# Optimization experiments

Hardware: AMD Instinct MI355X
Metric: run time of the kernel (lower is better)

## Reference

```python
"""One inference step of a hybrid diffusion / flow-matching backbone (DEPTH layers, shared weights).

Every layer: adaLN-modulated sandwich-normed parallel-head-group token mixer
(MLA attention | chunked spatial-gating MLP | short gated conv, one combined input
projection, one output projection) followed by an adaLN-modulated sandwich-normed
squared-ReLU MLP.

Inputs:
  x_prompt    (BATCH, SEQ, D_MODEL)                  context tokens of new requests
  x_sample    (DEC_BATCH, DEC_SEQ, D_MODEL)          noisy latent tokens (grid, GRID_W columns)
  cache_ckv   (DEC_BATCH, DEPTH, PAST_LEN, KV_LORA)  cached normalised MLA latent of context
  cache_krope (DEC_BATCH, DEPTH, PAST_LEN, QK_ROPE)  cached (unrotated) decoupled rope key of context
  c           (DEC_BATCH, D_MODEL)                   conditioning vector of latent requests
  c_ctx       (D_MODEL,)                             learned constant conditioning of context tokens
  + per-layer weights stacked along a leading DEPTH axis.
Output tuple:
  (y_prompt  (BATCH, SEQ, D_MODEL),
   y_sample  (DEC_BATCH, DEC_SEQ, D_MODEL),
   new_ckv   (BATCH, DEPTH, SEQ, KV_LORA),
   new_krope (BATCH, DEPTH, SEQ, QK_ROPE))
"""
import math
import jax, jax.numpy as jnp
from jax import lax

D_MODEL = 1024
BATCH = 32
SEQ = 256
DEPTH = 4
DEC_BATCH = 4
DEC_SEQ = 1024
PAST_LEN = 512

GRID_W = 64
N_HEADS_A = 4
QK_NOPE = 128
QK_ROPE = 64
V_HEAD = 128
Q_LORA = 384
KV_LORA = 256
WIDTH_A = N_HEADS_A * V_HEAD
ROPE_THETA = 10000.0
WIDTH_B = 256
N_HEADS_B = 4
HEAD_B = WIDTH_B // N_HEADS_B
CHUNK = 128
WIDTH_C = 256
CONV_W = 3
D_FF = 4 * D_MODEL
MIX_WIDTH = WIDTH_A + WIDTH_B + WIDTH_C
IN_SPLITS = (Q_LORA, KV_LORA, QK_ROPE, WIDTH_B, WIDTH_B, WIDTH_C, WIDTH_C, WIDTH_C)
IN_COLS = Q_LORA + KV_LORA + QK_ROPE + 2 * WIDTH_B + 3 * WIDTH_C
N_MOD = 6
EPS = 1e-6


def rmsnorm(x, g):
    xf = x.astype(jnp.float32)
    y = xf * lax.rsqrt(jnp.mean(xf * xf, axis=-1, keepdims=True) + EPS)
    return (y * g.astype(jnp.float32)).astype(x.dtype)


def axial_rope_tables(n_tokens):
    """cos/sin of shape (N, 2, QK_ROPE//4): axis 0 = grid row, axis 1 = grid column."""
    rows = n_tokens // GRID_W
    row = jnp.repeat(jnp.arange(rows, dtype=jnp.float32), GRID_W)
    col = jnp.tile(jnp.arange(GRID_W, dtype=jnp.float32), rows)
    nf = QK_ROPE // 4
    inv = ROPE_THETA ** (-jnp.arange(nf, dtype=jnp.float32) / nf)
    ang = jnp.stack([row[:, None] * inv, col[:, None] * inv], axis=1)
    return jnp.cos(ang), jnp.sin(ang)


def apply_axial_rope(x, cos, sin):
    """x (..., N, QK_ROPE); first half of dims rotated by row, second half by column."""
    xs = x.astype(jnp.float32).reshape(x.shape[:-1] + (2, 2, QK_ROPE // 4))
    x1, x2 = xs[..., 0, :], xs[..., 1, :]
    out = jnp.stack([x1 * cos - x2 * sin, x1 * sin + x2 * cos], axis=-2)
    return out.reshape(x.shape).astype(x.dtype)


def split_projection(z):
    idx, acc = [], 0
    for s in IN_SPLITS[:-1]:
        acc += s
        idx.append(acc)
    return jnp.split(z, idx, axis=-1)


def modulation(cond, w_ada, b_ada):
    """cond (B, D) -> six (B, 1, D) tensors: shift/scale/gate for mixer and for MLP."""
    m = jax.nn.silu(cond) @ w_ada + b_ada
    return jnp.split(m[:, None, :], N_MOD, axis=-1)


def mla_queries(q_c, g_q, w_uq):
    q = jnp.einsum('bnr,rhd->bhnd', rmsnorm(q_c, g_q), w_uq)
    return q[..., :QK_NOPE], q[..., QK_NOPE:]


def mla_keys_values(ckv, w_ukv):
    kv = jnp.einsum('blr,rhd->bhld', ckv, w_ukv)
    return kv[..., :QK_NOPE], kv[..., QK_NOPE:]


def mla_attend(q_nope, q_rope, k_nope, k_rope, v):
    b, _, n, _ = q_nope.shape
    scale = 1.0 / math.sqrt(QK_NOPE + QK_ROPE)
    s = (jnp.einsum('bhnd,bhld->bhnl', q_nope, k_nope)
         + jnp.einsum('bhnd,bld->bhnl', q_rope, k_rope)) * scale
    p = jax.nn.softmax(s.astype(jnp.float32), axis=-1).astype(v.dtype)
    o = jnp.einsum('bhnl,bhld->bnhd', p, v)
    return o.reshape(b, n, WIDTH_A)


def chunk_gmlp(u, v, g_v, w_s, b_s):
    """u * (W_s v + b) with W_s (N_HEADS_B, CHUNK, CHUNK) mixing positions inside each 128-chunk."""
    b, n, _ = v.shape
    vn = rmsnorm(v, g_v).reshape(b, n // CHUNK, CHUNK, N_HEADS_B, HEAD_B)
    mixed = jnp.einsum('hpq,bcqhd->bcphd', w_s, vn) + b_s.T[None, None, :, :, None]
    return u * mixed.reshape(b, n, WIDTH_B)


def short_conv(bg, cg, hh, w_conv):
    """B * centred depthwise width-3 conv(C * h)."""
    n = hh.shape[1]
    z = cg * hh
    pad = CONV_W // 2
    zp = jnp.pad(z, ((0, 0), (pad, pad), (0, 0)))
    y = zp[:, 0:n] * w_conv[0]
    for k in range(1, CONV_W):
        y = y + zp[:, k:k + n] * w_conv[k]
    return bg * y


def trunk_layer(x, cond, ctx_ckv, ctx_krope, rope,
                w_ada, b_ada, g_pre_mix, w_in, g_q, w_uq, g_kv, w_ukv,
                g_v, w_s, b_s, w_conv, w_out, g_post_mix,
                g_pre_ffn, w_ff1, w_ff2, g_post_ffn):
    """Context mode when ctx_ckv is None (no position, attend to self only);
    latent mode otherwise (axial rope, one softmax over cached context keys + latent keys)."""
    sh1, sc1, ga1, sh2, sc2, ga2 = modulation(cond, w_ada, b_ada)
    h = rmsnorm(x, g_pre_mix) * (1.0 + sc1) + sh1
    q_c, ckv_raw, kr, u, v, bg, cg, hh = split_projection(h @ w_in)
    u = jax.nn.gelu(u)
    v = jax.nn.gelu(v)
    ckv = rmsnorm(ckv_raw, g_kv)
    q_nope, q_rope = mla_queries(q_c, g_q, w_uq)
    k_nope, v_a = mla_keys_values(ckv, w_ukv)
    if ctx_ckv is None:
        o_a = mla_attend(q_nope, q_rope, k_nope, kr, v_a)
    else:
        cos, sin = rope
        q_rope = apply_axial_rope(q_rope, cos, sin)
        kr_lat = apply_axial_rope(kr, cos, sin)
        kc_nope, vc = mla_keys_values(ctx_ckv, w_ukv)
        o_a = mla_attend(q_nope, q_rope,
                         jnp.concatenate([kc_nope, k_nope], axis=2),
                         jnp.concatenate([ctx_krope, kr_lat], axis=1),
                         jnp.concatenate([vc, v_a], axis=2))
    o_b = chunk_gmlp(u, v, g_v, w_s, b_s)
    o_c = short_conv(bg, cg, hh, w_conv)
    mix = jnp.concatenate([o_a, o_b, o_c], axis=-1) @ w_out
    x = x + ga1 * rmsnorm(mix, g_post_mix)
    h2 = rmsnorm(x, g_pre_ffn) * (1.0 + sc2) + sh2
    f = jnp.square(jax.nn.relu(h2 @ w_ff1)) @ w_ff2
    x = x + ga2 * rmsnorm(f, g_post_ffn)
    return x, ckv, kr


def setup_inputs(seed: int = 0) -> dict:
    key = jax.random.key(seed)
    ks = jax.random.split(key, 24)
    f32 = jnp.float32

    def nrm(k, shape, scale):
        return jax.random.normal(k, shape, f32) * scale

    def gain(k, shape):
        return 1.0 + 0.02 * jax.random.normal(k, shape, f32)

    return {
        "x_prompt": nrm(ks[0], (BATCH, SEQ, D_MODEL), 1.0),
        "x_sample": nrm(ks[1], (DEC_BATCH, DEC_SEQ, D_MODEL), 1.0),
        "cache_ckv": nrm(ks[2], (DEC_BATCH, DEPTH, PAST_LEN, KV_LORA), 1.0),
        "cache_krope": nrm(ks[3], (DEC_BATCH, DEPTH, PAST_LEN, QK_ROPE), 1.0),
        "c": nrm(ks[4], (DEC_BATCH, D_MODEL), 1.0),
        "c_ctx": nrm(ks[5], (D_MODEL,), 1.0),
        "w_ada": nrm(ks[6], (DEPTH, D_MODEL, N_MOD * D_MODEL), 0.5 * D_MODEL ** -0.5),
        "b_ada": nrm(ks[7], (DEPTH, N_MOD * D_MODEL), 0.02),
        "g_pre_mix": gain(ks[8], (DEPTH, D_MODEL)),
        "w_in": nrm(ks[9], (DEPTH, D_MODEL, IN_COLS), D_MODEL ** -0.5),
        "g_q": gain(ks[10], (DEPTH, Q_LORA)),
        "w_uq": nrm(ks[11], (DEPTH, Q_LORA, N_HEADS_A, QK_NOPE + QK_ROPE), Q_LORA ** -0.5),
        "g_kv": gain(ks[12], (DEPTH, KV_LORA)),
        "w_ukv": nrm(ks[13], (DEPTH, KV_LORA, N_HEADS_A, QK_NOPE + V_HEAD), KV_LORA ** -0.5),
        "g_v": gain(ks[14], (DEPTH, WIDTH_B)),
        "w_s": nrm(ks[15], (DEPTH, N_HEADS_B, CHUNK, CHUNK), CHUNK ** -0.5),
        "b_s": 1.0 + nrm(ks[16], (DEPTH, N_HEADS_B, CHUNK), 0.02),
        "w_conv": nrm(ks[17], (DEPTH, CONV_W, WIDTH_C), CONV_W ** -0.5),
        "w_out": nrm(ks[18], (DEPTH, MIX_WIDTH, D_MODEL), MIX_WIDTH ** -0.5),
        "g_post_mix": gain(ks[19], (DEPTH, D_MODEL)),
        "g_pre_ffn": gain(ks[20], (DEPTH, D_MODEL)),
        "w_ff1": nrm(ks[21], (DEPTH, D_MODEL, D_FF), D_MODEL ** -0.5),
        "w_ff2": nrm(ks[22], (DEPTH, D_FF, D_MODEL), D_FF ** -0.5),
        "g_post_ffn": gain(ks[23], (DEPTH, D_MODEL)),
    }


def reference(x_prompt, x_sample, cache_ckv, cache_krope, c, c_ctx,
              w_ada, b_ada, g_pre_mix, w_in, g_q, w_uq, g_kv, w_ukv,
              g_v, w_s, b_s, w_conv, w_out, g_post_mix,
              g_pre_ffn, w_ff1, w_ff2, g_post_ffn):
    rope = axial_rope_tables(x_sample.shape[1])
    cond_ctx = c_ctx[None, :]
    xp, xs = x_prompt, x_sample
    ckv_list, kr_list = [], []
    for l in range(DEPTH):
        layer_w = (w_ada[l], b_ada[l], g_pre_mix[l], w_in[l], g_q[l], w_uq[l], g_kv[l], w_ukv[l],
                   g_v[l], w_s[l], b_s[l], w_conv[l], w_out[l], g_post_mix[l],
                   g_pre_ffn[l], w_ff1[l], w_ff2[l], g_post_ffn[l])
        xp, ckv_l, kr_l = trunk_layer(xp, cond_ctx, None, None, None, *layer_w)
        ckv_list.append(ckv_l)
        kr_list.append(kr_l)
        xs, _, _ = trunk_layer(xs, c, cache_ckv[:, l], cache_krope[:, l], rope, *layer_w)
    new_ckv = jnp.stack(ckv_list, axis=1)
    new_krope = jnp.stack(kr_list, axis=1)
    return (xp, xs, new_ckv, new_krope)
```

## Files before the change

kernel.hip:

```cpp
#include <hip/hip_runtime.h>
#include <hip/hip_cooperative_groups.h>
#include <cstdio>
namespace cg = cooperative_groups;

#ifndef MK_PER_PHASE
#define MK_PER_PHASE 0
#endif

#ifndef PROBE_DUP
#define PROBE_DUP -1
#endif
#define LAS __attribute__((address_space(3)))
typedef unsigned short bf16;
typedef short bf16x8 __attribute__((ext_vector_type(8)));
typedef float f32x2 __attribute__((ext_vector_type(2)));
typedef float f32x4 __attribute__((ext_vector_type(4)));
typedef float f32x16 __attribute__((ext_vector_type(16)));
typedef unsigned u32x2 __attribute__((ext_vector_type(2)));
typedef unsigned u32x4 __attribute__((ext_vector_type(4)));

constexpr int DM = 1024, NTOK_P = 8192, NTOK_S = 4096, NTOK = 12288, NROWKV = 14336;
constexpr int DEPTH = 4, INC = 1984, DFF = 4096;
constexpr int ZQ = 0, ZCKV = 384, ZKR = 640, ZU = 704, ZV = 960, ZBG = 1216, ZCG = 1472, ZHH = 1728;
constexpr float EPS = 1e-6f;
// ... 226 lines not shown
        const int row0 = u.pm * 256 + wr * 64 + fr, col0 = u.pn * 256 + wc * 32 + 8 * fq;
#pragma unroll
        for (int ai = 0; ai < 2; ++ai)
#pragma unroll
            for (int m = 0; m < 4; ++m) { bf16* rowp = O + (size_t)(row0 + ai * 128 + m * 16) * ldc + col0;
#pragma unroll
                for (int bj = 0; bj < 2; ++bj) { f32x4 v0 = acc[ai][bj][m][0], v1 = acc[ai][bj][m][1];
                    if (col0 + bj * 128 >= ncols) continue;
                    if (ACT) {
#pragma unroll
                    for (int j = 0; j < 4; ++j) { const float a = fmaxf(v0[j], 0.f), b = fmaxf(v1[j], 0.f); v0[j] = a * a; v1[j] = b * b; } }
                    u32x4 w; w.x = cvt_pk_bf16(v0[0], v0[1]); w.y = cvt_pk_bf16(v0[2], v0[3]); w.z = cvt_pk_bf16(v1[0], v1[1]); w.w = cvt_pk_bf16(v1[2], v1[3]);
                    *(u32x4*)(rowp + bj * 128) = w; } }
    }
};
struct EpiQ {
    static constexpr bool PERM = false;
    bf16* Q; const float* ropec; const float* ropes;
    __device__ __forceinline__ void operator()(const f32x4 (&acc)[2][2][4][2], const pg8::Unit& u, int wr, int wc, int, int) const {
        const int ln = fresh_lane(), fr = ln & 15, fq = ln >> 4;
        const int row0 = u.pm * 256 + wr * 64 + fr; const bool sample = u.pm >= 32;
#pragma unroll
        for (int bj = 0; bj < 2; ++bj) {
            const int g0 = u.pn * 256 + bj * 128 + wc * 32, within0 = g0 % 192; const bool isrope = within0 >= 128; const int a = (within0 - 128) >> 5;
#pragma unroll
            for (int ai = 0; ai < 2; ++ai)
#pragma unroll
                for (int m = 0; m < 4; ++m) { const int row = row0 + ai * 128 + m * 16;
                    f32x4 x1 = acc[ai][bj][m][0], x2 = acc[ai][bj][m][1];
                    if (sample && isrope) { const int ntok = (row - NTOK_P) & 1023;
                        const f32x4 cs = *(const f32x4*)(ropec + ntok * 32 + a * 16 + 4 * fq), sn = *(const f32x4*)(ropes + ntok * 32 + a * 16 + 4 * fq);
                        const f32x4 o1 = x1 * cs - x2 * sn, o2 = x1 * sn + x2 * cs; x1 = o1; x2 = o2; }
                    x1 = x1 * QSCALE; x2 = x2 * QSCALE;
                    bf16* p = Q + (size_t)row * 768 + g0 + 4 * fq;
                    *(u32x2*)p = pk4(x1); *(u32x2*)(p + 16) = pk4(x2); asm volatile("" ::: "memory"); }
        }
    }
};
struct EpiKV {
    static constexpr bool PERM = false;
    bf16* KN; bf16* VTP; bf16* VTS;
    __device__ __forceinline__ void operator()(const f32x4 (&acc)[2][2][4][2], const pg8::Unit& u, int wr, int wc, int, int) const {
        const int ln = fresh_lane(), fr = ln & 15, fq = ln >> 4;
        const int h = u.pn, pm = u.pm;
        bf16* vt; int keys, keybase;
        if (pm < 32) { vt = VTP + (size_t)((pm * 4 + h) * 128) * 256; keys = 256; keybase = 0; }
        else if (pm < 48) { const int b = (pm - 32) >> 2; vt = VTS + (size_t)((b * 4 + h) * 128) * 1536; keys = 1536; keybase = 512 + ((pm - 32) & 3) * 256; }
        else { const int b = (pm - 48) >> 1; vt = VTS + (size_t)((b * 4 + h) * 128) * 1536; keys = 1536; keybase = ((pm - 48) & 1) * 256; }
#pragma unroll
        for (int ai = 0; ai < 2; ++ai)
#pragma unroll
            for (int m = 0; m < 4; ++m) { const int rloc = wr * 64 + fr + ai * 128 + m * 16;
                bf16* kp = KN + (size_t)(pm * 256 + rloc) * 512 + h * 128 + wc * 32 + 4 * fq;
#pragma unroll
                for (int n = 0; n < 2; ++n) *(u32x2*)(kp + 16 * n) = pk4(acc[ai][0][m][n]);
#pragma unroll
                for (int n = 0; n < 2; ++n) { const f32x4 v = acc[ai][1][m][n]; const u32x2 w = pk4(v);
                    bf16* vp = vt + (size_t)(wc * 32 + 16 * n + 4 * fq) * keys + keybase + rloc;
                    vp[0] = (bf16)(w.x & 0xffffu); vp[keys] = (bf16)(w.x >> 16); vp[2 * keys] = (bf16)(w.y & 0xffffu); vp[3 * keys] = (bf16)(w.y >> 16); }
                asm volatile("" ::: "memory");
            }
    }
};

struct Args {
    const float *x_prompt, *x_sample, *cache_ckv, *cache_krope, *c, *c_ctx, *w_ada, *b_ada, *g_pre_mix, *w_in, *g_q, *w_uq, *g_kv, *w_ukv,
                *g_v, *w_s, *b_s, *w_conv, *w_out, *g_post_mix, *g_pre_ffn, *w_ff1, *w_ff2, *g_post_ffn;
    float* out; unsigned char* ws; int ph_lo, ph_hi;
};

__device__ __forceinline__ void p0_transpose_item(const float* W, int K, int N, bf16* WT, LAS float* scr, int item, int lane) {
    const int nblk = N / 32, kb = item / nblk, nb = item % nblk, k0 = 64 * kb, n0 = 32 * nb;
#pragma unroll 8
    for (int i = 0; i < 32; ++i) { const int kk = 2 * i + (lane >> 5); scr[kk * 33 + (lane & 31)] = W[(size_t)(k0 + kk) * N + n0 + (lane & 31)]; }
    asm volatile("s_waitcnt lgkmcnt(0)" ::: "memory");
    const int c = lane & 7;
#pragma unroll
    for (int j = 0; j < 4; ++j) { const int n = (lane >> 3) + 8 * j; const LAS float* s = scr + (8 * c) * 33 + n;
        u32x4 o; o.x = cvt_pk_bf16(s[0 * 33], s[1 * 33]); o.y = cvt_pk_bf16(s[2 * 33], s[3 * 33]); o.z = cvt_pk_bf16(s[4 * 33], s[5 * 33]); o.w = cvt_pk_bf16(s[6 * 33], s[7 * 33]);
        *(u32x4*)(WT + (size_t)(n0 + n) * K + k0 + 8 * c) = o; }
    asm volatile("s_waitcnt lgkmcnt(0)" ::: "memory");
}

__device__ __forceinline__ void phase_prologue(const Args& A, LAS unsigned char* lds, int wave) {
    const int lane = fresh_lane(), tid = wave * 64 + lane;
    unsigned char* ws = A.ws;
    const int bid = blockIdx.x, G = gridDim.x;
    { const int gt = bid * 512 + tid;
      if (gt < 32768) { const int n = gt >> 5, a = (gt >> 4) & 1, f = gt & 15; const int pos = a == 0 ? (n >> 6) : (n & 63);
          double inv = 1.0; for (int i = 0; i < f; ++i) inv *= 0.5623413251903491;
          double rev = (double)pos * inv * 0.15915494309189535; rev -= floor(rev);
          const float rf = (float)rev;
          ((float*)(ws + WS_ROPE))[gt] = __builtin_amdgcn_cosf(rf); ((float*)(ws + WS_ROPE))[32768 + gt] = __builtin_amdgcn_sinf(rf); } }
    for (int it = bid; it < 192; it += G) {
        const int l = it / 48, cgp = it % 48;
        LAS float* sl = (LAS float*)lds;
        for (int i = tid; i < 5120; i += 512) { const int ci = i >> 10, k = i & 1023; const float v = ci == 0 ? A.c_ctx[k] : A.c[(ci - 1) * 1024 + k]; sl[i] = v / (1.0f + __expf(-v)); }
        __syncthreads();
        float a0[5], a1[5];
#pragma unroll
        for (int ci = 0; ci < 5; ++ci) { a0[ci] = 0.f; a1[ci] = 0.f; }
        const float* wp = A.w_ada + ((size_t)l * 1024 + wave * 128) * 6144 + cgp * 128 + 2 * lane;
#pragma unroll 8
        for (int kk = 0; kk < 128; ++kk) { const f32x2 wv = *(const f32x2*)(wp + (size_t)kk * 6144); const int k = wave * 128 + kk;
#pragma unroll
            for (int ci = 0; ci < 5; ++ci) { const float s = sl[ci * 1024 + k]; a0[ci] += s * wv.x; a1[ci] += s * wv.y; } }
        LAS float* part = (LAS float*)(lds + 32768);
#pragma unroll
        for (int ci = 0; ci < 5; ++ci) { part[(wave * 5 + ci) * 128 + 2 * lane] = a0[ci]; part[(wave * 5 + ci) * 128 + 2 * lane + 1] = a1[ci]; }
        __syncthreads();
        for (int i = tid; i < 640; i += 512) { const int ci = i >> 7, col = i & 127; float s = 0.f;
#pragma unroll
            for (int w = 0; w < 8; ++w) s += part[(w * 5 + ci) * 128 + col];
            const int gcol = cgp * 128 + col; ((float*)(ws + WS_MOD))[(l * 5 + ci) * 6144 + gcol] = s + A.b_ada[l * 6144 + gcol]; }
        __syncthreads();
    }
    LAS float* scr = (LAS float*)(lds + wave * 16384);
    const int gw = bid * 8 + wave, NGW = G * 8;
    constexpr int I_IN = 16 * 62, I_UQ = 6 * 24, I_UKV = 4 * 32, I_OUT = 16 * 32, I_F1 = 16 * 128, I_F2 = 64 * 32, I_L = I_IN + I_UQ + I_UKV + I_OUT + I_F1 + I_F2;
    for (int it = gw; it < 4 * I_L; it += NGW) {
        const int l = it / I_L; int r = it % I_L;
        if (r < I_IN) { p0_transpose_item(A.w_in + (size_t)l * 1024 * INC, 1024, INC, (bf16*)(ws + WS_WIN) + (size_t)l * 2048 * 1024, scr, r, lane); continue; } r -= I_IN;
        if (r < I_UQ) { p0_transpose_item(A.w_uq + (size_t)l * 384 * 768, 384, 768, (bf16*)(ws + WS_WUQ) + (size_t)l * 768 * 384, scr, r, lane); continue; } r -= I_UQ;
        if (r < I_UKV) { p0_transpose_item(A.w_ukv + (size_t)l * 256 * 1024, 256, 1024, (bf16*)(ws + WS_WUKV) + (size_t)l * 1024 * 256, scr, r, lane); continue; } r -= I_UKV;
        if (r < I_OUT) { p0_transpose_item(A.w_out + (size_t)l * 1024 * 1024, 1024, 1024, (bf16*)(ws + WS_WOUT) + (size_t)l * 1024 * 1024, scr, r, lane); continue; } r -= I_OUT;
        if (r < I_F1) { p0_transpose_item(A.w_ff1 + (size_t)l * 1024 * 4096, 1024, 4096, (bf16*)(ws + WS_WFF1) + (size_t)l * 4096 * 1024, scr, r, lane); continue; } r -= I_F1;
        p0_transpose_item(A.w_ff2 + (size_t)l * 4096 * 1024, 4096, 1024, (bf16*)(ws + WS_WFF2) + (size_t)l * 1024 * 4096, scr, r, lane);
    }
}

__device__ __forceinline__ int cond_of_row(int r) { return r < NTOK_P ? 0 : 1 + ((r - NTOK_P) >> 10); }

__device__ __forceinline__ void norm_mod_store(const f32x4 (&v)[4], const LAS float* g, const LAS float* sc, const LAS float* sh, bf16* hrow, int lane) {
    float ss = 0.f;
#pragma unroll
    for (int j = 0; j < 4; ++j) ss += sumsq4(v[j]);
    const float rstd = 1.0f / sqrtf(wave_sum(ss, lane) * (1.0f / 1024.0f) + EPS);
#pragma unroll
    for (int j = 0; j < 4; ++j) { const int idx = 4 * lane + 256 * j;
        const f32x4 gg = *(const LAS f32x4*)(g + idx), s1 = *(const LAS f32x4*)(sc + idx), s0 = *(const LAS f32x4*)(sh + idx);
        const f32x4 o = v[j] * rstd * gg * (1.0f + s1) + s0;
        *(u32x2*)(hrow + idx) = pk4(o); }
}
__device__ __forceinline__ const float* x_in_row(const Args& A, int r) { return r < NTOK_P ? A.x_prompt + (size_t)r * 1024 : A.x_sample + (size_t)(r - NTOK_P) * 1024; }
__device__ __forceinline__ void fill_vec(LAS float* dst, const float* src, int tid) { if (tid < 256) *(LAS f32x4*)(dst + 4 * tid) = *(const f32x4*)(src + 4 * tid); }

__device__ __forceinline__ void phase_pre(const Args& A, LAS unsigned char* lds, int lane, int wave) {
    const int gw = blockIdx.x * 8 + wave, NGW = gridDim.x * 8;
    const float* mod = (const float*)(A.ws + WS_MOD); bf16* H = (bf16*)(A.ws + WS_H);
    LAS float* P = (LAS float*)lds;
    { const int t2 = (wave & 3) * 64 + lane, hv = wave >> 2;
      for (int v = hv; v < 11; v += 2) { const float* src = v == 0 ? A.g_pre_mix : (v <= 5 ? mod + (size_t)(v - 1) * 6144 + 1024 : mod + (size_t)(v - 6) * 6144);
          const int slot = v == 0 ? 1 : (v <= 5 ? 7 + (v - 1) : 12 + (v - 6));
          *(LAS f32x4*)(P + slot * 1024 + 4 * t2) = *(const f32x4*)(src + 4 * t2); } }
    __syncthreads();
    for (int r0 = gw; r0 < NTOK; r0 += 2 * NGW) {
        f32x4 v[2][4];
#pragma unroll
        for (int u = 0; u < 2; ++u) { const float* xr = x_in_row(A, r0 + u * NGW);
#pragma unroll
            for (int j = 0; j < 4; ++j) v[u][j] = *(const f32x4*)(xr + 4 * lane + 256 * j); }
#pragma unroll
        for (int u = 0; u < 2; ++u) { const int r = r0 + u * NGW, ci = cond_of_row(r);
            norm_mod_store(v[u], P + 1024, P + (7 + ci) * 1024, P + (12 + ci) * 1024, H + (size_t)r * 1024, lane); }
    }
    __syncthreads();
}

__device__ __forceinline__ void phase_post(const Args& A, int l, int which, LAS unsigned char* lds, int lane, int wave) {
    const int gw = blockIdx.x * 8 + wave, NGW = gridDim.x * 8;
    const float* mod = (const float*)(A.ws + WS_MOD); bf16* H = (bf16*)(A.ws + WS_H); const bf16* MIX = (const bf16*)(A.ws + WS_MIX);
    const bool first = (l == 0 && which == 0), has_h = (which == 0) || (l < DEPTH - 1);
    LAS float* P = (LAS float*)lds;
    { const int t2 = (wave & 3) * 64 + lane, hv = wave >> 2;
      const int l2 = which == 0 ? l : l + 1;
      for (int v = hv; v < 17; v += 2) { const float* src;
          if (v == 0) src = (which == 0 ? A.g_post_mix : A.g_post_ffn) + l * 1024;
          else if (v == 1) src = which == 0 ? A.g_pre_ffn + l * 1024 : A.g_pre_mix + (l2 < DEPTH ? l2 : l) * 1024;
          else if (v < 7) src = mod + (size_t)(l * 5 + (v - 2)) * 6144 + (which == 0 ? 2048 : 5120);
          else if (v < 12) src = mod + (size_t)((l2 < DEPTH ? l2 : l) * 5 + (v - 7)) * 6144 + (which == 0 ? 4096 : 1024);
          else src = mod + (size_t)((l2 < DEPTH ? l2 : l) * 5 + (v - 12)) * 6144 + (which == 0 ? 3072 : 0);
          *(LAS f32x4*)(P + v * 1024 + 4 * t2) = *(const f32x4*)(src + 4 * t2); } }
    __syncthreads();
    for (int r0 = gw; r0 < NTOK; r0 += 2 * NGW) {
        f32x4 v[2][4], t[2][4];
#pragma unroll
        for (int u = 0; u < 2; ++u) { const int r = r0 + u * NGW;
            const float* xr = first ? x_in_row(A, r) : A.out + (size_t)r * 1024; const bf16* tr = MIX + (size_t)r * 1024;
#pragma unroll
            for (int j = 0; j < 4; ++j) { v[u][j] = *(const f32x4*)(xr + 4 * lane + 256 * j); t[u][j] = ld4bf(tr + 4 * lane + 256 * j); } }
#pragma unroll
        for (int u = 0; u < 2; ++u) { const int r = r0 + u * NGW; const LAS float* ga = P + (2 + cond_of_row(r)) * 1024;
            float ss = 0.f;
#pragma unroll
            for (int j = 0; j < 4; ++j) ss += sumsq4(t[u][j]);
            const float rstd = 1.0f / sqrtf(wave_sum(ss, lane) * (1.0f / 1024.0f) + EPS);
#pragma unroll
            for (int j = 0; j < 4; ++j) { const int idx = 4 * lane + 256 * j;
                const f32x4 gg = *(const LAS f32x4*)(P + idx), gv = *(const LAS f32x4*)(ga + idx);
                v[u][j] = v[u][j] + gv * (t[u][j] * rstd * gg);
                *(f32x4*)(A.out + (size_t)r * 1024 + idx) = v[u][j]; } }
        if (has_h) {
#pragma unroll
            for (int u = 0; u < 2; ++u) { const int r = r0 + u * NGW, ci = cond_of_row(r);
                norm_mod_store(v[u], P + 1024, P + (7 + ci) * 1024, P + (12 + ci) * 1024, H + (size_t)r * 1024, lane); } }
    }
    __syncthreads();
}

__device__ __forceinline__ void phase_split(const Args& A, int l, int lane, int wave) {
    const int gw = blockIdx.x * 8 + wave, NGW = gridDim.x * 8;
// ... 25 lines not shown
            uu[u] = ld4bf(z + ZU + 4 * lane); vv[u] = ld4bf(z + ZV + 4 * lane); bg[u] = ld4bf(z + ZBG + 4 * lane);
            zc[u] = ld4bf(z + ZCG + 4 * lane) * ld4bf(z + ZHH + 4 * lane);
            zm[u] = (f32x4){0.f, 0.f, 0.f, 0.f}; zp[u] = zm[u];
            if (n > 0) zm[u] = ld4bf(z - INC + ZCG + 4 * lane) * ld4bf(z - INC + ZHH + 4 * lane);
            if (n < len - 1) zp[u] = ld4bf(z + INC + ZCG + 4 * lane) * ld4bf(z + INC + ZHH + 4 * lane);
            cs[u] = 1.f; sn[u] = 0.f;
            if (!prompt) { const int a = lane >> 5, f = lane & 15; cs[u] = ropec[n * 32 + a * 16 + f]; sn[u] = ropes[n * 32 + a * 16 + f]; } }
#pragma unroll
        for (int u = 0; u < 2; ++u) { const int r = r0 + u * NGW; const bool prompt = r < NTOK_P; const int n = prompt ? (r & 255) : ((r - NTOK_P) & 1023);
            { float ss = 0.f;
#pragma unroll
              for (int j = 0; j < 3; ++j) ss += q[u][j].x * q[u][j].x + q[u][j].y * q[u][j].y;
              const float rstd = 1.0f / sqrtf(wave_sum(ss, lane) * (1.0f / 384.0f) + EPS);
#pragma unroll
              for (int j = 0; j < 3; ++j) *(unsigned*)(QN + (size_t)r * 384 + 2 * lane + 128 * j) = cvt_pk_bf16(q[u][j].x * rstd * gq[j].x, q[u][j].y * rstd * gq[j].y); }
            { const float rstd = 1.0f / sqrtf(wave_sum(sumsq4(cv[u]), lane) * (1.0f / 256.0f) + EPS);
              const f32x4 c2 = cv[u] * rstd * gkv;
              if (prompt) *(f32x4*)(out_ckv + ((size_t)((r >> 8) * 4 + l) * 256 + n) * 256 + 4 * lane) = c2;
              *(u32x2*)(CKVN + (size_t)r * 256 + 4 * lane) = pk4(c2); }
            { float k2 = kr[u];
              if (prompt) out_kr[((size_t)((r >> 8) * 4 + l) * 256 + n) * 64 + lane] = k2;
              else { const float partner = shx(k2, 16, lane); const int p = (lane >> 4) & 1;
                  k2 = p == 0 ? k2 * cs[u] - partner * sn[u] : partner * sn[u] + k2 * cs[u]; }
              KRB[(size_t)r * 64 + lane] = (bf16)(cvt_pk_bf16(k2, 0.f) & 0xffffu); }
            *(u32x2*)(UG + (size_t)r * 256 + 4 * lane) = pk4(gelu4(uu[u]));
            { f32x4 v = gelu4(vv[u]);
              const float rstd = 1.0f / sqrtf(wave_sum(sumsq4(v), lane) * (1.0f / 256.0f) + EPS);
              *(u32x2*)(VN + (size_t)r * 256 + 4 * lane) = pk4(v * rstd * gvv); }
            { const f32x4 y = zm[u] * wc0 + zc[u] * wc1 + zp[u] * wc2;
              *(u32x2*)(CC + (size_t)r * 1024 + 768 + 4 * lane) = pk4(bg[u] * y); }
        }
    }
}

#define MFMA32(a, b, c) __builtin_amdgcn_mfma_f32_32x32x16_bf16((a), (b), (c), 0, 0, 0)
constexpr int AT_KROW = 400, AT_VROW = 144, AT_KBYTES = 64 * AT_KROW, AT_STAGE = AT_KBYTES + 128 * AT_VROW;
__device__ __forceinline__ void attn_store_tile(const f32x16& ot, float inv, bf16* crow  , int t, int hh) {
#pragma unroll
    for (int g = 0; g < 4; ++g) { u32x2 w; w.x = cvt_pk_bf16(ot[4 * g] * inv, ot[4 * g + 1] * inv); w.y = cvt_pk_bf16(ot[4 * g + 2] * inv, ot[4 * g + 3] * inv);
        *(u32x2*)(crow + 32 * t + 8 * g + 4 * hh) = w; }
}

__device__ __forceinline__ void phase_mixer(const Args& A, int l, LAS unsigned char* lds, int lane_in, int wave) {
    unsigned char* ws = A.ws;
    const bf16* Q = (const bf16*)(ws + WS_Q); const bf16* KN = (const bf16*)(ws + WS_KNOPE); const bf16* KRB = (const bf16*)(ws + WS_KRB);
    const bf16* VTP = (const bf16*)(ws + WS_VTP); const bf16* VTS = (const bf16*)(ws + WS_VTS);
    const bf16* UG = (const bf16*)(ws + WS_UG); const bf16* VN = (const bf16*)(ws + WS_VN);
    bf16* CC = (bf16*)(ws + WS_CONCAT);
#ifndef PROBE_MIX
#define PROBE_MIX 0
#endif
    for (int rnd = 0; rnd < (PROBE_MIX ? 3 : 2); ++rnd) {
        int it;
        if (rnd == 0) it = blockIdx.x; else if (rnd == 1) { if (blockIdx.x < 128 || blockIdx.x >= 224) continue; it = 256 + (int)blockIdx.x - 128; }
        else { if (PROBE_MIX == 1) { if (blockIdx.x >= 128) break; it = blockIdx.x; } else if (PROBE_MIX == 2) { if (blockIdx.x < 128) break; it = blockIdx.x; } else { if (blockIdx.x < 128 || blockIdx.x >= 224) break; it = 256 + (int)blockIdx.x - 128; } }
        if (it >= 352) break;
        int lane = lane_in; asm volatile("" : "+v"(lane));
        const int rho = lane & 31, hh = lane >> 5, tid = wave * 64 + lane;
        if (it < 256) {
            int h, q0, keys, nkeys, split, rowA, rowB; const bf16* vt;
            const bool heavy = it < 128;
            if (heavy) {
                const int xj = it >> 3, pr = 2 * (it & 7) + (xj >> 3), b = pr >> 2, qt = xj & 7; h = pr & 3;
                q0 = NTOK_P + b * 1024 + qt * 128 + (wave & 3) * 32; keys = 1536; nkeys = 1536; split = 512; rowA = NTOK + b * 512; rowB = NTOK_P + b * 1024;
                vt = VTS + (size_t)((b * 4 + h) * 128) * 1536; }
            else { const int i2 = it - 128, b = i2 >> 2; h = i2 & 3; q0 = b * 256 + wave * 32; keys = 256; nkeys = 256; split = 0; rowA = 0; rowB = b * 256;
                vt = VTP + (size_t)((b * 4 + h) * 128) * 256; }
            bf16x8 qf[12];
            { const bf16* qp = Q + (size_t)(q0 + rho) * 768 + h * 192 + 8 * hh;
#pragma unroll
              for (int ks = 0; ks < 12; ++ks) qf[ks] = *(const bf16x8*)(qp + 16 * ks); }
            f32x16 o[4];
#pragma unroll
            for (int t = 0; t < 4; ++t)
#pragma unroll
                for (int i = 0; i < 16; ++i) o[t][i] = 0.f;
            float m = -1e30f, lsum = 0.f;
            int kslot[2], kcol[2], vd[2], vc[2];
#pragma unroll
            for (int j = 0; j < 2; ++j) { const int c = tid + 512 * j, kap = c >> 4; kcol[j] = c & 15;
                kslot[j] = (kap & 32) + (kap & 3) + 4 * ((kap >> 4) & 1) + 8 * ((kap >> 2) & 3);
                vd[j] = c >> 3; vc[j] = c & 7; }
            const int rkap = tid >> 3, rc8 = tid & 7, rslot = (rkap & 32) + (rkap & 3) + 4 * ((rkap >> 4) & 1) + 8 * ((rkap >> 2) & 3);
            u32x4 skA[2], srA, svA[2], skB[2], srB, svB[2];
#define AT_GLD16(dst, ptr) asm volatile("global_load_dwordx4 %0, %1, off" : "=v"(dst) : "v"(ptr) : "memory")
#define AT_GLOAD(sk, sr, sv, k0) do { const int rb_ = (k0) < split ? rowA + (k0) : rowB + ((k0) - split); \
                _Pragma("unroll") for (int j = 0; j < 2; ++j) AT_GLD16(sk[j], KN + (size_t)(rb_ + ((tid + 512 * j) >> 4)) * 512 + h * 128 + kcol[j] * 8); \
                AT_GLD16(sr, KRB + (size_t)(rb_ + rkap) * 64 + rc8 * 8); \
                _Pragma("unroll") for (int j = 0; j < 2; ++j) AT_GLD16(sv[j], vt + (size_t)vd[j] * keys + (k0) + vc[j] * 8); } while (0)
#define AT_WAIT5(sk, sr, sv) asm volatile("s_waitcnt vmcnt(5)" : "+v"(sk[0]), "+v"(sk[1]), "+v"(sr), "+v"(sv[0]), "+v"(sv[1]) :: "memory")
#define AT_SWRITE(sk, sr, sv, buf) do { LAS unsigned char* sb_ = lds + (buf) * AT_STAGE; \
                _Pragma("unroll") for (int j = 0; j < 2; ++j) *(LAS u32x4*)(sb_ + kslot[j] * AT_KROW + kcol[j] * 16) = sk[j]; \
                *(LAS u32x4*)(sb_ + rslot * AT_KROW + 256 + rc8 * 16) = sr; \
                _Pragma("unroll") for (int j = 0; j < 2; ++j) *(LAS u32x4*)(sb_ + AT_KBYTES + vd[j] * AT_VROW + vc[j] * 16) = sv[j]; } while (0)
            const int ntile = nkeys >> 6;
            const int blk_lo = heavy ? (wave >> 2) : 0, blk_hi = heavy ? blk_lo + 1 : 2;
#pragma unroll
            for (int ks = 0; ks < 12; ++ks) asm volatile("" :: "v"(qf[ks]));
            asm volatile("s_waitcnt vmcnt(0)" ::: "memory");
            AT_GLOAD(skA, srA, svA, 0); AT_GLOAD(skB, srB, svB, 64);
            AT_WAIT5(skA, srA, svA);
            AT_SWRITE(skA, srA, svA, 0);
            __syncthreads();
            for (int tI = 0; tI < ntile; tI += 2) {
                AT_GLOAD(skA, srA, svA, (tI + 2 < ntile ? tI + 2 : tI) * 64);
                { const LAS unsigned char* sb = lds;
                for (int blk = blk_lo; blk < blk_hi; ++blk) {
                    const LAS unsigned char* kp = sb + (32 * blk + rho) * AT_KROW + hh * 16;
                    f32x16 sc, scb;
#pragma unroll
                    for (int i = 0; i < 16; ++i) { sc[i] = 0.f; scb[i] = 0.f; }
#pragma unroll
                    for (int ks = 0; ks < 12; ks += 2) { sc = MFMA32(*(const LAS bf16x8*)(kp + ks * 32), qf[ks], sc); scb = MFMA32(*(const LAS bf16x8*)(kp + ks * 32 + 32), qf[ks + 1], scb); }
                    sc = sc + scb;
                    float mx = sc[0];
#pragma unroll
                    for (int i = 1; i < 16; ++i) mx = fmaxf(mx, sc[i]);
                    mx = fmaxf(mx, shx(mx, 32, lane));
                    const float mn = fmaxf(m, mx), alpha = __builtin_amdgcn_exp2f(m - mn);
                    float ps = 0.f;
#pragma unroll
                    for (int i = 0; i < 16; ++i) { sc[i] = __builtin_amdgcn_exp2f(sc[i] - mn); ps += sc[i]; }
                    lsum = lsum * alpha + ps; m = mn;
#pragma unroll
                    for (int t = 0; t < 4; ++t) o[t] = o[t] * alpha;
                    bf16x8 pb[2];
#pragma unroll
                    for (int s2 = 0; s2 < 2; ++s2) { u32x4 w; w.x = cvt_pk_bf16(sc[8 * s2 + 0], sc[8 * s2 + 1]); w.y = cvt_pk_bf16(sc[8 * s2 + 2], sc[8 * s2 + 3]); w.z = cvt_pk_bf16(sc[8 * s2 + 4], sc[8 * s2 + 5]); w.w = cvt_pk_bf16(sc[8 * s2 + 6], sc[8 * s2 + 7]);
                        pb[s2] = __builtin_bit_cast(bf16x8, w); }
                    const LAS unsigned char* vp = sb + AT_KBYTES + rho * AT_VROW + (32 * blk + 16 * hh) * 2;
#pragma unroll
                    for (int t = 0; t < 4; ++t)
#pragma unroll
                        for (int s2 = 0; s2 < 2; ++s2) o[t] = MFMA32(*(const LAS bf16x8*)(vp + 32 * t * AT_VROW + 16 * s2), pb[s2], o[t]);
                }
                }
                AT_WAIT5(skB, srB, svB);
                AT_SWRITE(skB, srB, svB, 1);
                __syncthreads();
                AT_GLOAD(skB, srB, svB, (tI + 3 < ntile ? tI + 3 : tI + 1) * 64);
                { const LAS unsigned char* sb = lds + AT_STAGE;
                for (int blk = blk_lo; blk < blk_hi; ++blk) {
                    const LAS unsigned char* kp = sb + (32 * blk + rho) * AT_KROW + hh * 16;
                    f32x16 sc, scb;
#pragma unroll
                    for (int i = 0; i < 16; ++i) { sc[i] = 0.f; scb[i] = 0.f; }
#pragma unroll
                    for (int ks = 0; ks < 12; ks += 2) { sc = MFMA32(*(const LAS bf16x8*)(kp + ks * 32), qf[ks], sc); scb = MFMA32(*(const LAS bf16x8*)(kp + ks * 32 + 32), qf[ks + 1], scb); }
                    sc = sc + scb;
                    float mx = sc[0];
#pragma unroll
                    for (int i = 1; i < 16; ++i) mx = fmaxf(mx, sc[i]);
                    mx = fmaxf(mx, shx(mx, 32, lane));
                    const float mn = fmaxf(m, mx), alpha = __builtin_amdgcn_exp2f(m - mn);
                    float ps = 0.f;
#pragma unroll
                    for (int i = 0; i < 16; ++i) { sc[i] = __builtin_amdgcn_exp2f(sc[i] - mn); ps += sc[i]; }
                    lsum = lsum * alpha + ps; m = mn;
#pragma unroll
                    for (int t = 0; t < 4; ++t) o[t] = o[t] * alpha;
                    bf16x8 pb[2];
#pragma unroll
                    for (int s2 = 0; s2 < 2; ++s2) { u32x4 w; w.x = cvt_pk_bf16(sc[8 * s2 + 0], sc[8 * s2 + 1]); w.y = cvt_pk_bf16(sc[8 * s2 + 2], sc[8 * s2 + 3]); w.z = cvt_pk_bf16(sc[8 * s2 + 4], sc[8 * s2 + 5]); w.w = cvt_pk_bf16(sc[8 * s2 + 6], sc[8 * s2 + 7]);
                        pb[s2] = __builtin_bit_cast(bf16x8, w); }
                    const LAS unsigned char* vp = sb + AT_KBYTES + rho * AT_VROW + (32 * blk + 16 * hh) * 2;
#pragma unroll
                    for (int t = 0; t < 4; ++t)
#pragma unroll
                        for (int s2 = 0; s2 < 2; ++s2) o[t] = MFMA32(*(const LAS bf16x8*)(vp + 32 * t * AT_VROW + 16 * s2), pb[s2], o[t]);
                }
                }
                AT_WAIT5(skA, srA, svA);
                AT_SWRITE(skA, srA, svA, 0);
                __syncthreads();
            }
            asm volatile("s_waitcnt vmcnt(0)" : "+v"(skB[0]), "+v"(skB[1]), "+v"(srB), "+v"(svB[0]), "+v"(svB[1]) :: "memory");
            __syncthreads();
#undef AT_GLOAD
#undef AT_GLD16
#undef AT_WAIT5
#undef AT_SWRITE
            lsum += shx(lsum, 32, lane);
            bf16* crow = CC + (size_t)(q0 + rho) * 1024 + h * 128;
            if (!heavy) { const float inv = 1.0f / lsum;
#pragma unroll
                for (int t = 0; t < 4; ++t) attn_store_tile(o[t], inv, crow, t, hh);
            } else {
                const int half = wave >> 2;
                LAS float* mine = (LAS float*)(lds + wave * 8704);
                LAS const float* theirs = (LAS const float*)(lds + (wave ^ 4) * 8704);
#pragma unroll
                for (int t2 = 0; t2 < 2; ++t2)
#pragma unroll
                    for (int i = 0; i < 16; ++i) mine[(t2 * 16 + i) * 64 + lane] = half == 0 ? o[2 + t2][i] : o[t2][i];
                if (hh == 0) { mine[2048 + rho] = m; mine[2080 + rho] = lsum; }
                __syncthreads();
                const float mp = theirs[2048 + rho], lp = theirs[2080 + rho];
                const float mg = fmaxf(m, mp), wo = __builtin_amdgcn_exp2f(m - mg), wp = __builtin_amdgcn_exp2f(mp - mg);
                const float inv = 1.0f / (wo * lsum + wp * lp);
#pragma unroll
                for (int t2 = 0; t2 < 2; ++t2) { f32x16 acc;
#pragma unroll
                    for (int i = 0; i < 16; ++i) acc[i] = wo * (half == 0 ? o[t2][i] : o[2 + t2][i]) + wp * theirs[(t2 * 16 + i) * 64 + lane];
                    attn_store_tile(acc, inv, crow, half * 2 + t2, hh); }
                __syncthreads();
            }
        } else {
            const int c = it - 256;
            LAS bf16* vnT = (LAS bf16*)lds;
#pragma unroll
            for (int pass = 0; pass < 8; ++pass) { const int u = wave + 8 * pass, qq = (u & 1) * 64 + lane, c8 = (u >> 1) * 8;
                const bf16x8 v = *(const bf16x8*)(VN + (size_t)(c * 128 + qq) * 256 + c8);
#pragma unroll
                for (int j = 0; j < 8; ++j) vnT[(c8 + j) * 136 + qq] = (bf16)v[j]; }
            __syncthreads();
            const int hd = wave & 3, ph = wave >> 2;
#pragma unroll
            for (int pp = 0; pp < 2; ++pp) { const int pt = 2 * ph + pp;
                f32x16 acc[2];
#pragma unroll
                for (int d = 0; d < 2; ++d)
#pragma unroll
                    for (int i = 0; i < 16; ++i) acc[d][i] = 0.f;
                const float* wrow = A.w_s + ((size_t)(l * 4 + hd) * 128 + 32 * pt + rho) * 128 + 8 * hh;
                f32x4 wv[16];
#pragma unroll
                for (int ks = 0; ks < 8; ++ks) { wv[2 * ks] = *(const f32x4*)(wrow + 16 * ks); wv[2 * ks + 1] = *(const f32x4*)(wrow + 16 * ks + 4); }
#pragma unroll
                for (int ks = 0; ks < 8; ++ks) { const f32x4 w0 = wv[2 * ks], w1 = wv[2 * ks + 1];
                    u32x4 w; w.x = cvt_pk_bf16(w0.x, w0.y); w.y = cvt_pk_bf16(w0.z, w0.w); w.z = cvt_pk_bf16(w1.x, w1.y); w.w = cvt_pk_bf16(w1.z, w1.w);
                    const bf16x8 af = __builtin_bit_cast(bf16x8, w);
#pragma unroll
                    for (int d = 0; d < 2; ++d) { const bf16x8 bfr = *(const LAS bf16x8*)(vnT + (hd * 64 + 32 * d + rho) * 136 + 16 * ks + 8 * hh); acc[d] = MFMA32(af, bfr, acc[d]); } }
                float bs[16]; bf16 ugv[2][16];
#pragma unroll
                for (int i = 0; i < 16; ++i) { const int p = 32 * pt + (i & 3) + 8 * (i >> 2) + 4 * hh; bs[i] = A.b_s[(l * 4 + hd) * 128 + p];
#pragma unroll
                    for (int d = 0; d < 2; ++d) ugv[d][i] = UG[((size_t)c * 128 + p) * 256 + hd * 64 + 32 * d + rho]; }
#pragma unroll
                for (int d = 0; d < 2; ++d) { const int col = hd * 64 + 32 * d + rho;
#pragma unroll
                    for (int i = 0; i < 16; ++i) { const int p = 32 * pt + (i & 3) + 8 * (i >> 2) + 4 * hh; const size_t row = (size_t)c * 128 + p;
                        const float mixed = acc[d][i] + bs[i];
                        const float ug = __uint_as_float((unsigned)ugv[d][i] << 16);
                        CC[row * 1024 + 512 + col] = (bf16)(cvt_pk_bf16(ug * mixed, 0.f) & 0xffffu); } }
            }
            __syncthreads();
        }
    }
}

__global__ void __launch_bounds__(512, 2) fwd_megakernel(Args A) {
    extern __shared__ __attribute__((aligned(16))) unsigned char smem[];
    LAS unsigned char* lds = (LAS unsigned char*)smem;
    const int wave0 = __builtin_amdgcn_readfirstlane((int)threadIdx.x >> 6);
    unsigned* const bar = (unsigned*)(A.ws + WS_BAR);
    volatile LAS unsigned* const barst = (volatile LAS unsigned*)(lds + LDS_BARST);
    const unsigned xcc = xb_xcc_id();
    if (wave0 == 0) { const int l0 = fresh_lane(); if (l0 < 2) barst[l0] = 0u; if (l0 == 0 && A.ph_hi - A.ph_lo > 1) (void)xb_add(&bar[XB_XCNT(xcc)], 1u); }
    __syncthreads();
    if (A.ph_lo < 0) cg::this_grid().sync();
    bool dup_done = false; (void)dup_done;
    for (int ph = A.ph_lo; ph < A.ph_hi; ++ph) {
        const int wave = wave0;
#define LANE fresh_lane()
#define TID (wave * 64 + fresh_lane())
        unsigned char* ws = A.ws; asm volatile("" : "+s"(ws));
        if (ph == 0) phase_prologue(A, lds, wave);
        else if (ph == 1) phase_pre(A, lds, LANE, wave);
        else {
            const int l = (ph - 2) / 9, k = (ph - 2) % 9;
            const int G = gridDim.x, bid = blockIdx.x;
            if (k == 0) {
                pg8::Gemm g{(const bf16*)(ws + WS_H), (const bf16*)(ws + WS_WIN) + (size_t)l * 2048 * 1024, NTOK, 2048, 1024}; pg8::StaticOrder S; S.init(NTOK, 2048, G, bid);
                EpiB16<0> E{(bf16*)(ws + WS_Z), INC, INC}; pg8::gemm_phase<EpiB16<0>, pg8::StaticOrder>(lds, g, S, E, TID);
            } else if (k == 1) phase_split(A, l, LANE, wave);
            else if (k == 2) {
                { pg8::Gemm g{(const bf16*)(ws + WS_QN), (const bf16*)(ws + WS_WUQ) + (size_t)l * 768 * 384, NTOK, 768, 384}; pg8::StaticOrder S; S.init(NTOK, 768, G, bid);
                  EpiQ E{(bf16*)(ws + WS_Q), (const float*)(ws + WS_ROPE), (const float*)(ws + WS_ROPE) + 32768}; pg8::gemm_phase<EpiQ, pg8::StaticOrder>(lds, g, S, E, TID); }
                                { pg8::Gemm g{(const bf16*)(ws + WS_CKVN), (const bf16*)(ws + WS_WUKV) + (size_t)l * 1024 * 256, NROWKV, 1024, 256}; pg8::StaticOrder S; S.init(NROWKV, 1024, G, (bid + G - 144 % G) % G);
                  EpiKV E{(bf16*)(ws + WS_KNOPE), (bf16*)(ws + WS_VTP), (bf16*)(ws + WS_VTS)}; pg8::gemm_phase<EpiKV, pg8::StaticOrder>(lds, g, S, E, TID); }
            } else if (k == 3) phase_mixer(A, l, lds, LANE, wave);
            else if (k == 4 || k == 7) {
                const bool o = (k == 4);
                pg8::Gemm g{(const bf16*)(ws + (o ? WS_CONCAT : WS_ACT)), o ? (const bf16*)(ws + WS_WOUT) + (size_t)l * 1024 * 1024 : (const bf16*)(ws + WS_WFF2) + (size_t)l * 1024 * 4096, NTOK, 1024, o ? 1024 : 4096};
                pg8::StaticOrder S; S.init(NTOK, 1024, G, bid);
                EpiB16<0> E{(bf16*)(ws + WS_MIX), 1024, 1024}; pg8::gemm_phase<EpiB16<0>, pg8::StaticOrder>(lds, g, S, E, TID);
            } else if (k == 5) phase_post(A, l, 0, lds, LANE, wave);
            else if (k == 6) {
                pg8::Gemm g{(const bf16*)(ws + WS_H), (const bf16*)(ws + WS_WFF1) + (size_t)l * 4096 * 1024, NTOK, 4096, 1024}; pg8::StaticOrder S; S.init(NTOK, 4096, G, bid);
                EpiB16<1> E{(bf16*)(ws + WS_ACT), 4096, 4096}; pg8::gemm_phase<EpiB16<1>, pg8::StaticOrder>(lds, g, S, E, TID);
            } else phase_post(A, l, 1, lds, LANE, wave);
        }
        if (ph + 1 < A.ph_hi) xcd_barrier(bar, xcc, barst, wave == 0 && fresh_lane() == 0);
#if PROBE_DUP >= 0
        {
            bool again = false;
            if (PROBE_DUP == 100) { if (ph + 1 < A.ph_hi) xcd_barrier(bar, xcc, barst, wave == 0 && fresh_lane() == 0); }
            else if (!dup_done) {
                const int kk = ph >= 2 ? (ph - 2) % 9 : -1;
                if (PROBE_DUP == 50) again = (ph == 0);
                else if (PROBE_DUP == 60) again = (kk == 0 || kk == 2 || kk == 4 || kk == 6 || kk == 7);
                else again = (kk == PROBE_DUP);
            }
            if (again) { dup_done = true; --ph; } else dup_done = false;
        }
#endif
    }
}

constexpr int N_PHASES = 2 + 9 * DEPTH;

extern "C" void kernel_launch(void* const* d_in, const int* in_sizes, int n_in, void* d_out, int out_size, void* d_ws, size_t ws_size, hipStream_t stream) {
    static int grid = 0;
    if (grid == 0) {
        if (n_in != 24 || ws_size < WS_END || in_sizes[9] != DEPTH * 1024 * INC) { fprintf(stderr, "kernel_launch: unexpected problem (n_in %d, ws %zu, w_in %d)\n", n_in, ws_size, n_in > 9 ? in_sizes[9] : -1); grid = -1; return; }
        int dev = 0, cus = 0, per_cu = 0;
        hipGetDevice(&dev); hipDeviceGetAttribute(&cus, hipDeviceAttributeMultiprocessorCount, dev);
        if (hipFuncSetAttribute((const void*)fwd_megakernel, hipFuncAttributeMaxDynamicSharedMemorySize, LDS_BYTES) != hipSuccess) { fprintf(stderr, "kernel_launch: hipFuncSetAttribute failed\n"); grid = -1; return; }
        if (hipOccupancyMaxActiveBlocksPerMultiprocessor(&per_cu, (const void*)fwd_megakernel, 512, LDS_BYTES) != hipSuccess || per_cu < 1) { fprintf(stderr, "kernel_launch: occupancy query says %d\n", per_cu); per_cu = 1; }
        (void)hipGetLastError();
        grid = cus * 1;
        fprintf(stderr, "kernel_launch: grid %d (cus %d, per_cu %d)\n", grid, cus, per_cu);
    }
    if (grid < 0) return;
    if (hipMemsetAsync((char*)d_ws + WS_BAR, 0, 16384, stream) != hipSuccess) { fprintf(stderr, "kernel_launch: memset failed\n"); return; }
    Args a{};
    const float** ap = (const float**)&a;
    for (int i = 0; i < 24; ++i) ap[i] = (const float*)d_in[i];
    a.out = (float*)d_out; a.ws = (unsigned char*)d_ws;
#if MK_PER_PHASE
    for (int ph = 0; ph < N_PHASES; ++ph) { a.ph_lo = ph; a.ph_hi = ph + 1; hipLaunchKernelGGL(fwd_megakernel, dim3(grid), dim3(512), LDS_BYTES, stream, a); }
#else
    a.ph_lo = 0; a.ph_hi = N_PHASES;
    void* args[] = {&a};
    hipError_t e = hipLaunchCooperativeKernel((const void*)fwd_megakernel, dim3(grid), dim3(512), args, LDS_BYTES, stream);
    if (e != hipSuccess) fprintf(stderr, "kernel_launch: cooperative launch failed: %s (grid %d)\n", hipGetErrorString(e), grid);
#endif
}
```

Before: 2.002 ms.

## Defer per-layer weight conversion into FF2 phase idle blocks; simplify attention K/V pipeline

The prologue now converts only layer 0's weights to transposed bf16. Each later layer is converted during the previous layer's FF2 GEMM phase by blocks with index 192 and up, which appear to have spare time after their GEMM tiles. This moves most conversion work off the serial prologue but assumes those blocks are otherwise idle. The attention loop also replaces the hand-written asm double-register prefetch (vmcnt waits, two register sets) with plain loads into one set of registers and a single-tile loop, which may expose more load latency.

```diff
diff --git a/kernel.hip b/kernel.hip
--- a/kernel.hip
+++ b/kernel.hip
@@ -332,6 +332,21 @@
     asm volatile("s_waitcnt lgkmcnt(0)" ::: "memory");
 }
 
+__device__ __forceinline__ void convert_layer(const Args& A, LAS unsigned char* lds, int l, int gwi, int nw, int wave, int lane) {
+    unsigned char* ws = A.ws;
+    LAS float* scr = (LAS float*)(lds + wave * 16384);
+    constexpr int I_IN = 16 * 62, I_UQ = 6 * 24, I_UKV = 4 * 32, I_OUT = 16 * 32, I_F1 = 16 * 128, I_F2 = 64 * 32, I_L = I_IN + I_UQ + I_UKV + I_OUT + I_F1 + I_F2;
+    for (int it = gwi; it < I_L; it += nw) {
+        int r = it;
+        if (r < I_IN) { p0_transpose_item(A.w_in + (size_t)l * 1024 * INC, 1024, INC, (bf16*)(ws + WS_WIN) + (size_t)l * 2048 * 1024, scr, r, lane); continue; } r -= I_IN;
+        if (r < I_UQ) { p0_transpose_item(A.w_uq + (size_t)l * 384 * 768, 384, 768, (bf16*)(ws + WS_WUQ) + (size_t)l * 768 * 384, scr, r, lane); continue; } r -= I_UQ;
+        if (r < I_UKV) { p0_transpose_item(A.w_ukv + (size_t)l * 256 * 1024, 256, 1024, (bf16*)(ws + WS_WUKV) + (size_t)l * 1024 * 256, scr, r, lane); continue; } r -= I_UKV;
+        if (r < I_OUT) { p0_transpose_item(A.w_out + (size_t)l * 1024 * 1024, 1024, 1024, (bf16*)(ws + WS_WOUT) + (size_t)l * 1024 * 1024, scr, r, lane); continue; } r -= I_OUT;
+        if (r < I_F1) { p0_transpose_item(A.w_ff1 + (size_t)l * 1024 * 4096, 1024, 4096, (bf16*)(ws + WS_WFF1) + (size_t)l * 4096 * 1024, scr, r, lane); continue; } r -= I_F1;
+        p0_transpose_item(A.w_ff2 + (size_t)l * 4096 * 1024, 4096, 1024, (bf16*)(ws + WS_WFF2) + (size_t)l * 1024 * 4096, scr, r, lane);
+    }
+}
+
 __device__ __forceinline__ void phase_prologue(const Args& A, LAS unsigned char* lds, int wave) {
     const int lane = fresh_lane(), tid = wave * 64 + lane;
     unsigned char* ws = A.ws;
@@ -365,18 +380,7 @@
             const int gcol = cgp * 128 + col; ((float*)(ws + WS_MOD))[(l * 5 + ci) * 6144 + gcol] = s + A.b_ada[l * 6144 + gcol]; }
         __syncthreads();
     }
-    LAS float* scr = (LAS float*)(lds + wave * 16384);
-    const int gw = bid * 8 + wave, NGW = G * 8;
-    constexpr int I_IN = 16 * 62, I_UQ = 6 * 24, I_UKV = 4 * 32, I_OUT = 16 * 32, I_F1 = 16 * 128, I_F2 = 64 * 32, I_L = I_IN + I_UQ + I_UKV + I_OUT + I_F1 + I_F2;
-    for (int it = gw; it < 4 * I_L; it += NGW) {
-        const int l = it / I_L; int r = it % I_L;
-        if (r < I_IN) { p0_transpose_item(A.w_in + (size_t)l * 1024 * INC, 1024, INC, (bf16*)(ws + WS_WIN) + (size_t)l * 2048 * 1024, scr, r, lane); continue; } r -= I_IN;
-        if (r < I_UQ) { p0_transpose_item(A.w_uq + (size_t)l * 384 * 768, 384, 768, (bf16*)(ws + WS_WUQ) + (size_t)l * 768 * 384, scr, r, lane); continue; } r -= I_UQ;
-        if (r < I_UKV) { p0_transpose_item(A.w_ukv + (size_t)l * 256 * 1024, 256, 1024, (bf16*)(ws + WS_WUKV) + (size_t)l * 1024 * 256, scr, r, lane); continue; } r -= I_UKV;
-        if (r < I_OUT) { p0_transpose_item(A.w_out + (size_t)l * 1024 * 1024, 1024, 1024, (bf16*)(ws + WS_WOUT) + (size_t)l * 1024 * 1024, scr, r, lane); continue; } r -= I_OUT;
-        if (r < I_F1) { p0_transpose_item(A.w_ff1 + (size_t)l * 1024 * 4096, 1024, 4096, (bf16*)(ws + WS_WFF1) + (size_t)l * 4096 * 1024, scr, r, lane); continue; } r -= I_F1;
-        p0_transpose_item(A.w_ff2 + (size_t)l * 4096 * 1024, 4096, 1024, (bf16*)(ws + WS_WFF2) + (size_t)l * 1024 * 4096, scr, r, lane);
-    }
+    convert_layer(A, lds, 0, bid * 8 + wave, G * 8, wave, lane);
 }
 
 __device__ __forceinline__ int cond_of_row(int r) { return r < NTOK_P ? 0 : 1 + ((r - NTOK_P) >> 10); }
@@ -568,29 +572,22 @@
                 kslot[j] = (kap & 32) + (kap & 3) + 4 * ((kap >> 4) & 1) + 8 * ((kap >> 2) & 3);
                 vd[j] = c >> 3; vc[j] = c & 7; }
             const int rkap = tid >> 3, rc8 = tid & 7, rslot = (rkap & 32) + (rkap & 3) + 4 * ((rkap >> 4) & 1) + 8 * ((rkap >> 2) & 3);
-            u32x4 skA[2], srA, svA[2], skB[2], srB, svB[2];
-#define AT_GLD16(dst, ptr) asm volatile("global_load_dwordx4 %0, %1, off" : "=v"(dst) : "v"(ptr) : "memory")
-#define AT_GLOAD(sk, sr, sv, k0) do { const int rb_ = (k0) < split ? rowA + (k0) : rowB + ((k0) - split); \
-                _Pragma("unroll") for (int j = 0; j < 2; ++j) AT_GLD16(sk[j], KN + (size_t)(rb_ + ((tid + 512 * j) >> 4)) * 512 + h * 128 + kcol[j] * 8); \
-                AT_GLD16(sr, KRB + (size_t)(rb_ + rkap) * 64 + rc8 * 8); \
-                _Pragma("unroll") for (int j = 0; j < 2; ++j) AT_GLD16(sv[j], vt + (size_t)vd[j] * keys + (k0) + vc[j] * 8); } while (0)
-#define AT_WAIT5(sk, sr, sv) asm volatile("s_waitcnt vmcnt(5)" : "+v"(sk[0]), "+v"(sk[1]), "+v"(sr), "+v"(sv[0]), "+v"(sv[1]) :: "memory")
-#define AT_SWRITE(sk, sr, sv, buf) do { LAS unsigned char* sb_ = lds + (buf) * AT_STAGE; \
+            u32x4 sk[2], sr, sv[2];
+#define AT_GLOAD(k0) do { const int rb_ = (k0) < split ? rowA + (k0) : rowB + ((k0) - split); \
+                _Pragma("unroll") for (int j = 0; j < 2; ++j) sk[j] = *(const u32x4*)(KN + (size_t)(rb_ + ((tid + 512 * j) >> 4)) * 512 + h * 128 + kcol[j] * 8); \
+                sr = *(const u32x4*)(KRB + (size_t)(rb_ + rkap) * 64 + rc8 * 8); \
+                _Pragma("unroll") for (int j = 0; j < 2; ++j) sv[j] = *(const u32x4*)(vt + (size_t)vd[j] * keys + (k0) + vc[j] * 8); } while (0)
+#define AT_SWRITE(buf) do { LAS unsigned char* sb_ = lds + (buf) * AT_STAGE; \
                 _Pragma("unroll") for (int j = 0; j < 2; ++j) *(LAS u32x4*)(sb_ + kslot[j] * AT_KROW + kcol[j] * 16) = sk[j]; \
                 *(LAS u32x4*)(sb_ + rslot * AT_KROW + 256 + rc8 * 16) = sr; \
                 _Pragma("unroll") for (int j = 0; j < 2; ++j) *(LAS u32x4*)(sb_ + AT_KBYTES + vd[j] * AT_VROW + vc[j] * 16) = sv[j]; } while (0)
             const int ntile = nkeys >> 6;
             const int blk_lo = heavy ? (wave >> 2) : 0, blk_hi = heavy ? blk_lo + 1 : 2;
-#pragma unroll
-            for (int ks = 0; ks < 12; ++ks) asm volatile("" :: "v"(qf[ks]));
-            asm volatile("s_waitcnt vmcnt(0)" ::: "memory");
-            AT_GLOAD(skA, srA, svA, 0); AT_GLOAD(skB, srB, svB, 64);
-            AT_WAIT5(skA, srA, svA);
-            AT_SWRITE(skA, srA, svA, 0);
+            AT_GLOAD(0); AT_SWRITE(0);
             __syncthreads();
-            for (int tI = 0; tI < ntile; tI += 2) {
-                AT_GLOAD(skA, srA, svA, (tI + 2 < ntile ? tI + 2 : tI) * 64);
-                { const LAS unsigned char* sb = lds;
+            for (int tI = 0; tI < ntile; ++tI) {
+                if (tI + 1 < ntile) AT_GLOAD((tI + 1) * 64);
+                { const LAS unsigned char* sb = lds + (tI & 1) * AT_STAGE;
                 for (int blk = blk_lo; blk < blk_hi; ++blk) {
                     const LAS unsigned char* kp = sb + (32 * blk + rho) * AT_KROW + hh * 16;
                     f32x16 sc, scb;
@@ -621,50 +618,10 @@
                         for (int s2 = 0; s2 < 2; ++s2) o[t] = MFMA32(*(const LAS bf16x8*)(vp + 32 * t * AT_VROW + 16 * s2), pb[s2], o[t]);
                 }
                 }
-                AT_WAIT5(skB, srB, svB);
-                AT_SWRITE(skB, srB, svB, 1);
-                __syncthreads();
-                AT_GLOAD(skB, srB, svB, (tI + 3 < ntile ? tI + 3 : tI + 1) * 64);
-                { const LAS unsigned char* sb = lds + AT_STAGE;
-                for (int blk = blk_lo; blk < blk_hi; ++blk) {
-                    const LAS unsigned char* kp = sb + (32 * blk + rho) * AT_KROW + hh * 16;
-                    f32x16 sc, scb;
-#pragma unroll
-                    for (int i = 0; i < 16; ++i) { sc[i] = 0.f; scb[i] = 0.f; }
-#pragma unroll
-                    for (int ks = 0; ks < 12; ks += 2) { sc = MFMA32(*(const LAS bf16x8*)(kp + ks * 32), qf[ks], sc); scb = MFMA32(*(const LAS bf16x8*)(kp + ks * 32 + 32), qf[ks + 1], scb); }
-                    sc = sc + scb;
-                    float mx = sc[0];
-#pragma unroll
-                    for (int i = 1; i < 16; ++i) mx = fmaxf(mx, sc[i]);
-                    mx = fmaxf(mx, shx(mx, 32, lane));
-                    const float mn = fmaxf(m, mx), alpha = __builtin_amdgcn_exp2f(m - mn);
-                    float ps = 0.f;
-#pragma unroll
-                    for (int i = 0; i < 16; ++i) { sc[i] = __builtin_amdgcn_exp2f(sc[i] - mn); ps += sc[i]; }
-                    lsum = lsum * alpha + ps; m = mn;
-#pragma unroll
-                    for (int t = 0; t < 4; ++t) o[t] = o[t] * alpha;
-                    bf16x8 pb[2];
-#pragma unroll
-                    for (int s2 = 0; s2 < 2; ++s2) { u32x4 w; w.x = cvt_pk_bf16(sc[8 * s2 + 0], sc[8 * s2 + 1]); w.y = cvt_pk_bf16(sc[8 * s2 + 2], sc[8 * s2 + 3]); w.z = cvt_pk_bf16(sc[8 * s2 + 4], sc[8 * s2 + 5]); w.w = cvt_pk_bf16(sc[8 * s2 + 6], sc[8 * s2 + 7]);
-                        pb[s2] = __builtin_bit_cast(bf16x8, w); }
-                    const LAS unsigned char* vp = sb + AT_KBYTES + rho * AT_VROW + (32 * blk + 16 * hh) * 2;
-#pragma unroll
-                    for (int t = 0; t < 4; ++t)
-#pragma unroll
-                        for (int s2 = 0; s2 < 2; ++s2) o[t] = MFMA32(*(const LAS bf16x8*)(vp + 32 * t * AT_VROW + 16 * s2), pb[s2], o[t]);
-                }
-                }
-                AT_WAIT5(skA, srA, svA);
-                AT_SWRITE(skA, srA, svA, 0);
+                if (tI + 1 < ntile) AT_SWRITE((tI + 1) & 1);
                 __syncthreads();
             }
-            asm volatile("s_waitcnt vmcnt(0)" : "+v"(skB[0]), "+v"(skB[1]), "+v"(srB), "+v"(svB[0]), "+v"(svB[1]) :: "memory");
-            __syncthreads();
 #undef AT_GLOAD
-#undef AT_GLD16
-#undef AT_WAIT5
 #undef AT_SWRITE
             lsum += shx(lsum, 32, lane);
             bf16* crow = CC + (size_t)(q0 + rho) * 1024 + h * 128;
@@ -772,6 +729,7 @@
                 pg8::Gemm g{(const bf16*)(ws + (o ? WS_CONCAT : WS_ACT)), o ? (const bf16*)(ws + WS_WOUT) + (size_t)l * 1024 * 1024 : (const bf16*)(ws + WS_WFF2) + (size_t)l * 1024 * 4096, NTOK, 1024, o ? 1024 : 4096};
                 pg8::StaticOrder S; S.init(NTOK, 1024, G, bid);
                 EpiB16<0> E{(bf16*)(ws + WS_MIX), 1024, 1024}; pg8::gemm_phase<EpiB16<0>, pg8::StaticOrder>(lds, g, S, E, TID);
+                if (!o && l + 1 < DEPTH && bid >= 192 && G > 192) convert_layer(A, lds, l + 1, (bid - 192) * 8 + wave, (G - 192) * 8, wave, LANE);
             } else if (k == 5) phase_post(A, l, 0, lds, LANE, wave);
             else if (k == 6) {
                 pg8::Gemm g{(const bf16*)(ws + WS_H), (const bf16*)(ws + WS_WFF1) + (size_t)l * 4096 * 1024, NTOK, 4096, 1024}; pg8::StaticOrder S; S.init(NTOK, 4096, G, bid);
```

Measured after the change: 1.967 ms. No clear change (-1.7%).
